# Kernel optimization log

Measured on AMD Instinct MI355X. Metric: run time of the kernel, lower is better.

## Reference

```python
import math
import jax
import jax.numpy as jnp
from jax import lax

D_MODEL = 1024
BATCH = 4
SEQ = 4096
DEPTH = 2

MEM_LEN = 256
EPS = 1e-6

MLA_HEADS = 4
MLA_Q_RANK = 256
MLA_KV_RANK = 128
MLA_NOPE = 128
MLA_ROPE = 64
MLA_V = 128
MLA_QK = MLA_NOPE + MLA_ROPE
ROPE_THETA = 10000.0
Q_BLOCK = 128

HG_HEADS = 4
HG_DK = 128
HG_DV = 128
HG_KW = HG_HEADS * HG_DK
HG_VW = HG_HEADS * HG_DV
HG_CHUNK = 64

S5_WIDTH = 512
S5_GROUP = 16
S5_GROUPS = S5_WIDTH // S5_GROUP
S5_STATE = 64

RW_HEADS = 8
RW_HEAD = 64
RW_WIDTH = RW_HEADS * RW_HEAD
RW_DECAY_LORA = 64
RW_AAA_LORA = 64
RW_GATE_LORA = 128
RW_MV_LORA = 32
RW_GN_EPS = 64e-5
RW_COLS = 3 * RW_WIDTH + RW_DECAY_LORA + RW_AAA_LORA + RW_GATE_LORA

N_BRANCH = 4
BRANCH_WIDTH = 512

X_HEADS = 4
X_HEAD_DIM = D_MODEL // X_HEADS

D_FF = 2816
CONV_W = 3

COL_SIZES = (MLA_Q_RANK, MLA_KV_RANK, MLA_ROPE,
             HG_KW, HG_KW, HG_VW, HG_VW,
             S5_WIDTH,
             RW_COLS,
             N_BRANCH * D_MODEL)
P_IN = MLA_Q_RANK + MLA_KV_RANK + MLA_ROPE + 2 * HG_KW + 2 * HG_VW + S5_WIDTH + RW_COLS + N_BRANCH * D_MODEL
RW_SIZES = (RW_WIDTH, RW_WIDTH, RW_WIDTH, RW_DECAY_LORA, RW_AAA_LORA, RW_GATE_LORA)


def split_cols(t, sizes):
    out, start = [], 0
    for n in sizes:
        out.append(t[..., start:start + n])
        start += n
    return out


def rmsnorm(x, g, eps=EPS):
    xf = x.astype(jnp.float32)
    y = xf * lax.rsqrt(jnp.mean(xf * xf, axis=-1, keepdims=True) + eps)
    return (y * g.astype(jnp.float32)).astype(x.dtype)


def rope_tables(positions):
    half = MLA_ROPE // 2
    inv_freq = ROPE_THETA ** (-jnp.arange(half, dtype=jnp.float32) / half)
    ang = positions.astype(jnp.float32)[..., None] * inv_freq
    return jnp.cos(ang), jnp.sin(ang)


def apply_rope(t, cos, sin):
    half = t.shape[-1] // 2
    t1, t2 = t[..., :half], t[..., half:]
    cos = cos.astype(t.dtype)
    sin = sin.astype(t.dtype)
    return jnp.concatenate([t1 * cos - t2 * sin, t1 * sin + t2 * cos], axis=-1)


def mla(cq, ckv, k_rope, cos, sin, q_norm, w_uq, kv_norm, w_ukv):
    B, S, _ = cq.shape
    H = MLA_HEADS
    q = (rmsnorm(cq, q_norm) @ w_uq).reshape(B, S, H, MLA_QK)
    kv = (rmsnorm(ckv, kv_norm) @ w_ukv).reshape(B, S, H, MLA_NOPE + MLA_V)
    q = jnp.concatenate([q[..., :MLA_NOPE],
                         apply_rope(q[..., MLA_NOPE:], cos[:, :, None], sin[:, :, None])], axis=-1)
    k_pe = apply_rope(k_rope, cos, sin)
    k = jnp.concatenate([kv[..., :MLA_NOPE],
                         jnp.broadcast_to(k_pe[:, :, None, :], (B, S, H, MLA_ROPE))], axis=-1)
    v = kv[..., MLA_NOPE:]
    q, k, v = (t.transpose(0, 2, 1, 3) for t in (q, k, v))
    nb = S // Q_BLOCK
    q_blocks = q.reshape(B, H, nb, Q_BLOCK, MLA_QK).transpose(2, 0, 1, 3, 4)
    k_pos = jnp.arange(S)
    scale = MLA_QK ** -0.5

    def one_block(args):
        qb, i = args
        s = jnp.einsum('bhqd,bhkd->bhqk', qb, k).astype(jnp.float32) * scale
        q_pos = i * Q_BLOCK + jnp.arange(Q_BLOCK)
        s = jnp.where(k_pos[None, :] <= q_pos[:, None], s, -jnp.inf)
        p = jax.nn.softmax(s, axis=-1).astype(v.dtype)
        return jnp.einsum('bhqk,bhkd->bhqd', p, v)

    o = lax.map(one_block, (q_blocks, jnp.arange(nb)))
    return o.transpose(1, 0, 3, 2, 4).reshape(B, S, H * MLA_V)


def hgrn2(qc, fc, ic, gc, lb, o_norm):
    B, S, _ = qc.shape
    H, C = HG_HEADS, HG_CHUNK
    f = lb + (1.0 - lb) * jax.nn.sigmoid(fc.astype(jnp.float32))
    logf = jnp.log(f)
    k = 1.0 - f

    def chunks(t, d):
        return t.astype(jnp.float32).reshape(B, S // C, C, H, d).transpose(1, 0, 3, 2, 4)

    xs = (chunks(qc, HG_DK), chunks(k, HG_DK), chunks(ic, HG_DV), chunks(logf, HG_DK))
    causal = jnp.tril(jnp.ones((C, C), dtype=bool))

    def step(state, inp):
        q, kk, v, lf = inp
        b = jnp.cumsum(lf, axis=2)
        diff = jnp.where(causal[:, :, None], b[:, :, :, None, :] - b[:, :, None, :, :], -jnp.inf)
        att = jnp.einsum('bhtk,bhsk,bhtsk->bhts', q, kk, jnp.exp(diff))
        o = (jnp.einsum('bhts,bhsv->bhtv', att, v)
             + jnp.einsum('bhtk,bhkv->bhtv', q * jnp.exp(b), state))
        b_last = b[:, :, -1:, :]
        state = (state * jnp.exp(b_last)[:, :, 0, :, None]
                 + jnp.einsum('bhsk,bhsv->bhkv', kk * jnp.exp(b_last - b), v))
        return state, o

    s0 = jnp.zeros((B, H, HG_DK, HG_DV), jnp.float32)
    _, o = lax.scan(step, s0, xs)
    o = o.transpose(1, 0, 3, 2, 4).reshape(B, S, H, HG_DV)
    o = o * lax.rsqrt(jnp.mean(o * o, axis=-1, keepdims=True) + EPS) * o_norm.astype(jnp.float32).reshape(H, HG_DV)
    o = o.reshape(B, S, HG_VW) * jax.nn.sigmoid(gc.astype(jnp.float32))
    return o.astype(qc.dtype)


def s5(u, A_re, A_im, log_step, B_re, B_im, C_re, C_im, D, w_glu, b_glu):
    Bn, S, _ = u.shape
    G, N = S5_GROUPS, S5_STATE
    f32 = jnp.float32
    uf = u.astype(f32).reshape(Bn, S, G, S5_GROUP)
    a_re = jnp.minimum(A_re.astype(f32), -1e-4)
    a_im = A_im.astype(f32)
    dt = jnp.exp(log_step.astype(f32))[:, None]
    mag = jnp.exp(dt * a_re)
    ab_re = mag * jnp.cos(dt * a_im)
    ab_im = mag * jnp.sin(dt * a_im)
    den = a_re * a_re + a_im * a_im
    z_re = ((ab_re - 1.0) * a_re + ab_im * a_im) / den
    z_im = (ab_im * a_re - (ab_re - 1.0) * a_im) / den
    Br, Bi = B_re.astype(f32), B_im.astype(f32)
    bb_re = z_re[..., None] * Br - z_im[..., None] * Bi
    bb_im = z_re[..., None] * Bi + z_im[..., None] * Br
    bu_re = jnp.einsum('bsgc,gnc->bsgn', uf, bb_re)
    bu_im = jnp.einsum('bsgc,gnc->bsgn', uf, bb_im)
    a_re_s = jnp.broadcast_to(ab_re[None, None], (Bn, S, G, N))
    a_im_s = jnp.broadcast_to(ab_im[None, None], (Bn, S, G, N))

    def combine(e1, e2):
        a1r, a1i, b1r, b1i = e1
        a2r, a2i, b2r, b2i = e2
        return (a2r * a1r - a2i * a1i,
                a2r * a1i + a2i * a1r,
                a2r * b1r - a2i * b1i + b2r,
                a2r * b1i + a2i * b1r + b2i)

    _, _, x_re, x_im = lax.associative_scan(combine, (a_re_s, a_im_s, bu_re, bu_im), axis=1)
    y = (jnp.einsum('bsgn,gcn->bsgc', x_re, C_re.astype(f32))
         - jnp.einsum('bsgn,gcn->bsgc', x_im, C_im.astype(f32)))
    y = y.reshape(Bn, S, S5_WIDTH) + D.astype(f32) * u.astype(f32)
    z = jax.nn.gelu(y)
    out = z * jax.nn.sigmoid(z @ w_glu.astype(f32) + b_glu.astype(f32))
    return out.astype(u.dtype)


def token_shift_mix(t, mu):
    prev = jnp.pad(t, ((0, 0), (1, 0), (0, 0)))[:, :-1]
    return t + (prev - t) * mu


def rwkv7(m, h, v_first, vres, w0, w_up, a0, a_up, g_up, k_k, k_a, r_k, ln_w, ln_b):
    B, S, _ = m.shape
    f32 = jnp.float32
    r, k, v, wd, ad, gd = split_cols(m, RW_SIZES)
    w_log = -jax.nn.softplus(-(w0 + jnp.tanh(wd) @ w_up)) - 0.5
    decay = jnp.exp(-jnp.exp(w_log.astype(f32)))
    a = jax.nn.sigmoid(a0 + ad @ a_up)
    g = jax.nn.sigmoid(gd) @ g_up
    if vres is not None:
        v_down, v_up, v_bias = vres
        v = v + (v_first - v) * jax.nn.sigmoid(v_bias + (h @ v_down) @ v_up)
    v_out = v

    def heads(t):
        return t.astype(f32).reshape(B, S, RW_HEADS, RW_HEAD)

    kk = heads(k * k_k)
    kk = kk * lax.rsqrt(jnp.sum(kk * kk, axis=-1, keepdims=True) + 1e-12)
    a_h = heads(a)
    k_a_h = k_a.astype(f32).reshape(RW_HEADS, RW_HEAD)
    k_h = heads(k) * (1.0 + (a_h - 1.0) * k_a_h)
    r_h, v_h, w_h = heads(r), heads(v), heads(decay)

    def step(st, inp):
        r_t, k_t, v_t, w_t, kk_t, a_t = inp
        sa = jnp.einsum('bhvk,bhk->bhv', st, -kk_t)
        st = (st * w_t[:, :, None, :] + sa[..., None] * (kk_t * a_t)[:, :, None, :]
              + v_t[..., None] * k_t[:, :, None, :])
        return st, jnp.einsum('bhvk,bhk->bhv', st, r_t)

    xs = tuple(t.transpose(1, 0, 2, 3) for t in (r_h, k_h, v_h, w_h, kk, a_h))
    s0 = jnp.zeros((B, RW_HEADS, RW_HEAD, RW_HEAD), f32)
    _, y = lax.scan(step, s0, xs)
    y = y.transpose(1, 0, 2, 3)
    mu = jnp.mean(y, axis=-1, keepdims=True)
    var = jnp.mean((y - mu) ** 2, axis=-1, keepdims=True)
    y = ((y - mu) * lax.rsqrt(var + RW_GN_EPS)).reshape(B, S, RW_WIDTH) * ln_w.astype(f32) + ln_b.astype(f32)
    bonus = jnp.sum(r_h * k_h * r_k.astype(f32), axis=-1, keepdims=True) * v_h
    y = (y + bonus.reshape(B, S, RW_WIDTH)) * g.astype(f32)
    return y.astype(m.dtype), v_out


def cross_attn(hq, hm, w_q, w_kv, w_o):
    B, S, D = hq.shape
    M = hm.shape[1]
    q = (hq @ w_q).reshape(B, S, X_HEADS, X_HEAD_DIM)
    kv = (hm @ w_kv).reshape(B, M, 2, X_HEADS, X_HEAD_DIM)
    k, v = kv[:, :, 0], kv[:, :, 1]
    s = jnp.einsum('bshd,bmhd->bhsm', q, k).astype(jnp.float32) * (X_HEAD_DIM ** -0.5)
    p = jax.nn.softmax(s, axis=-1).astype(v.dtype)
    o = jnp.einsum('bhsm,bmhd->bshd', p, v).reshape(B, S, D)
    return o @ w_o


def conv_ffn(h, w_gate_up, conv_w, conv_b, w_down):
    gu = h @ w_gate_up
    gate, up = gu[..., :D_FF], gu[..., D_FF:]
    gate = lax.conv_general_dilated(gate, conv_w[:, None, :].astype(gate.dtype), window_strides=(1,),
                                    padding=[(CONV_W - 1, 0)], dimension_numbers=('NWC', 'WIO', 'NWC'),
                                    feature_group_count=D_FF) + conv_b
# ... rest of the reference not shown
```

## Files before the change

### kernel.hip

```cpp
#include <hip/hip_runtime.h>
#include <hip/hip_cooperative_groups.h>
#include <cstdio>
#include <cstdint>
namespace cg = cooperative_groups;

typedef unsigned short bf16_t;
using bf16x8 = __attribute__((ext_vector_type(8))) short;
using s16x4 = __attribute__((ext_vector_type(4))) short;
using f32x4 = __attribute__((ext_vector_type(4))) float;
using f32x16 = __attribute__((ext_vector_type(16))) float;
using u32x4 = __attribute__((ext_vector_type(4))) unsigned;
#define DI __device__ __forceinline__

constexpr int T_ALL = 16384, SEQ = 4096, DM = 1024, TH = 8192;
constexpr int P_IN = 8896, GATE_OFF = 4800;
constexpr int PLD = 4864;
constexpr int PC_HG = 512, PC_S5 = 2560, PC_RW = 3072;
constexpr int D_FF = 2816;

constexpr size_t al256(size_t x) { return (x + 255) & ~(size_t)255; }
constexpr size_t OFF_WIN = 0;
constexpr size_t OFF_WQ = OFF_WIN + al256((size_t)P_IN * 1024 * 2);
constexpr size_t OFF_WBR = OFF_WQ + al256((size_t)768 * 256 * 2);
constexpr size_t OFF_WOUT = OFF_WBR + al256((size_t)4 * 1024 * 512 * 2);
// ... 38 lines not shown

constexpr int SMEM_BYTES = 73728;

struct Params {
  const float* in[51];
  const int* pos;
  float* out;
  char* ws;
};

DI bf16_t f2bf(float x) { unsigned u = __float_as_uint(x); u += 0x7fffu + ((u >> 16) & 1u); return (bf16_t)(u >> 16); }
DI float bf2f(bf16_t b) { return __uint_as_float(((unsigned)b) << 16); }
DI unsigned pack2(float a, float b) { return (unsigned)f2bf(a) | ((unsigned)f2bf(b) << 16); }
DI float bflo(unsigned u) { return __uint_as_float(u << 16); }
DI float bfhi(unsigned u) { return __uint_as_float(u & 0xffff0000u); }
DI float sigm(float x) { return __builtin_amdgcn_rcpf(1.f + __expf(-x)); }
template <int CTRL> DI float dppf(float v) {
  return __builtin_bit_cast(float, __builtin_amdgcn_update_dpp(0, __builtin_bit_cast(int, v), CTRL, 0xf, 0xf, false));
}
DI float red8(float v) { v += dppf<0xB1>(v); v += dppf<0x4E>(v); v += dppf<0x141>(v); return v; }
DI float red16(float v) { v = red8(v); v += dppf<0x140>(v); return v; }
DI int TID() { int t = threadIdx.x; asm volatile("" : "+v"(t)); return t; }
#define PHASE_IDS const int tid = TID(); const int lane = tid & 63, wave = tid >> 6; (void)lane; (void)wave;
DI float wave_sum(float v) { for (int o = 32; o > 0; o >>= 1) v += __shfl_xor(v, o); return v; }


#define XB_TMO      128
#define XB_XCNT(j)  (256  + 64 * (j))
#define XB_XSUB(j)  (1280 + 64 * (j))
#define XB_XGEN(j)  (2304 + 64 * (j))
#define XB_TOP      3328
#define XB_TOPGEN   3392
#define XCD_BAR_WORDS 3456
#define XB_SPIN_CAP (1u << 22)
#define LAS __attribute__((address_space(3)))
DI unsigned xb_ld(unsigned* p) { return __hip_atomic_load(p, __ATOMIC_RELAXED, __HIP_MEMORY_SCOPE_AGENT); }
DI unsigned xb_add(unsigned* p, unsigned v) { return __hip_atomic_fetch_add(p, v, __ATOMIC_RELAXED, __HIP_MEMORY_SCOPE_AGENT); }
DI unsigned xb_xcc_id() { return (unsigned)__builtin_amdgcn_s_getreg((3 << 11) | 20) & 0xFu; }
#define XB_SPIN(cond, bar) do { unsigned _sp = 0; while (cond) { __builtin_amdgcn_s_sleep(1); \
    if ((++_sp & 255u) == 0u) { if (xb_ld(&(bar)[XB_TMO])) break; if (_sp > XB_SPIN_CAP) { atomicAdd(&(bar)[XB_TMO], 1u); break; } } } } while (0)
struct XcdBarrier { unsigned* bar; unsigned x; volatile LAS unsigned* st; };
DI XcdBarrier xcd_barrier_post(unsigned* bar, volatile LAS unsigned* st) {
  XcdBarrier b; b.bar = bar; b.x = xb_xcc_id(); b.st = st;
  if (threadIdx.x == 0) (void)xb_add(&bar[XB_XCNT(b.x)], 1u);
  return b;
}
// ... 22 lines not shown
    const unsigned gen = old / nloc;
    if (old + 1u == (gen + 1u) * nloc) {
      __builtin_amdgcn_fence(__ATOMIC_RELEASE, "agent");
      asm volatile("s_waitcnt vmcnt(0)" ::: "memory");
      const unsigned og = xb_add(&bar[XB_TOP], 1u);
      const unsigned tg = og / nx;
      if (og + 1u == (tg + 1u) * nx) xb_add(&bar[XB_TOPGEN], 1u);
      else XB_SPIN(xb_ld(&bar[XB_TOPGEN]) == tg, bar);
      __builtin_amdgcn_fence(__ATOMIC_ACQUIRE, "agent");
      xb_add(&bar[XB_XGEN(b.x)], 1u);
      asm volatile("s_waitcnt vmcnt(0)" ::: "memory");
    } else {
      XB_SPIN(xb_ld(&bar[XB_XGEN(b.x)]) == gen, bar);
      __builtin_amdgcn_fence(__ATOMIC_ACQUIRE, "agent");
      asm volatile("s_waitcnt vmcnt(0)" ::: "memory");
    }
  }
  __syncthreads();
}

#define GLOAD16(dst, ptr) asm volatile("global_load_dwordx4 %0, %1, off" : "=v"(dst) : "v"(ptr))
template <int BN>
DI void gemm_acc(const bf16_t* __restrict__ A, int lda, const bf16_t* __restrict__ Bt, int ldb, int K, char* smem,
                 f32x4 (&acc)[4][BN / 32]) {
  constexpr int A_EL = 128 * 72, B_EL = BN * 72, BUF_EL = A_EL + B_EL;
  constexpr int NJ = BN / 32, BCH = BN / 32;
  bf16_t* sm = (bf16_t*)smem;
  const int tid = TID(), lane = tid & 63, wave = tid >> 6;
  const int wm = wave >> 1, wn = wave & 1, l16 = lane & 15, quad = lane >> 4;
  const int crow = tid >> 3, ccol = (tid & 7) * 8;
  u32x4 ra[4], rb[BCH];
  const bf16_t* Ap = A + (size_t)crow * lda + ccol;
  const bf16_t* Bp = Bt + (size_t)crow * ldb + ccol;
  const int nk = K >> 6;
#define GEMM_ISSUE(k0_)                                                                           \
  {                                                                                               \
    _Pragma("unroll") for (int i = 0; i < 4; ++i) GLOAD16(ra[i], Ap + (size_t)(32 * i) * lda + (k0_));   \
    _Pragma("unroll") for (int i = 0; i < BCH; ++i) GLOAD16(rb[i], Bp + (size_t)(32 * i) * ldb + (k0_)); \
  }
#define GEMM_LAND(buf_)                                                                           \
  {                                                                                               \
    if constexpr (BCH == 4)                                                                       \
      asm volatile("s_waitcnt vmcnt(0)" : "+v"(ra[0]), "+v"(ra[1]), "+v"(ra[2]), "+v"(ra[3]), "+v"(rb[0]), "+v"(rb[1]), "+v"(rb[2]), "+v"(rb[3])); \
    else                                                                                          \
      asm volatile("s_waitcnt vmcnt(0)" : "+v"(ra[0]), "+v"(ra[1]), "+v"(ra[2]), "+v"(ra[3]), "+v"(rb[0]), "+v"(rb[1])); \
    bf16_t* sa_ = sm + (buf_) * BUF_EL; bf16_t* sb_ = sa_ + A_EL;                                 \
    _Pragma("unroll") for (int i = 0; i < 4; ++i) *(u32x4*)(sa_ + (crow + 32 * i) * 72 + ccol) = ra[i];   \
    _Pragma("unroll") for (int i = 0; i < BCH; ++i) *(u32x4*)(sb_ + (crow + 32 * i) * 72 + ccol) = rb[i]; \
  }
  GEMM_ISSUE(0);
  GEMM_LAND(0);
  __syncthreads();
  for (int kt = 0; kt < nk; ++kt) {
    {
      const int k0 = ((kt + 1 < nk) ? (kt + 1) : kt) << 6;
      GEMM_ISSUE(k0);
    }
    __builtin_amdgcn_sched_barrier(0);
    {
      const bf16_t* sa = sm + (kt & 1) * BUF_EL; const bf16_t* sb = sa + A_EL;
#pragma unroll
      for (int ks = 0; ks < 2; ++ks) {
        bf16x8 a[4], b[NJ];
#pragma unroll
        for (int i = 0; i < 4; ++i) a[i] = *(const bf16x8*)(sa + (wm * 64 + i * 16 + l16) * 72 + ks * 32 + quad * 8);
#pragma unroll
        for (int j = 0; j < NJ; ++j) b[j] = *(const bf16x8*)(sb + (wn * (BN / 2) + j * 16 + l16) * 72 + ks * 32 + quad * 8);
#pragma unroll
        for (int i = 0; i < 4; ++i)
#pragma unroll
          for (int j = 0; j < NJ; ++j) acc[i][j] = __builtin_amdgcn_mfma_f32_16x16x32_bf16(b[j], a[i], acc[i][j], 0, 0, 0);
      }
    }
    __builtin_amdgcn_sched_barrier(0);
    GEMM_LAND((kt + 1) & 1);
    __syncthreads();
  }
#undef GEMM_ISSUE
#undef GEMM_LAND
}
template <int NJ> DI void zero_acc(f32x4 (&acc)[4][NJ]) {
#pragma unroll
  for (int i = 0; i < 4; ++i)
#pragma unroll
    for (int j = 0; j < NJ; ++j) acc[i][j] = f32x4{0.f, 0.f, 0.f, 0.f};
}
#define EPI_FOR(BN_)                                                                         \
  const int _t = TID(); const int _lane = _t & 63, _wave = _t >> 6;                              \
  const int _wm = _wave >> 1, _wn = _wave & 1, _l16 = _lane & 15, _quad = _lane >> 4;        \
  _Pragma("unroll") for (int i = 0; i < 4; ++i)                                              \
  _Pragma("unroll") for (int j = 0; j < (BN_) / 32; ++j)                                     \
  _Pragma("unroll") for (int r = 0; r < 4; ++r)
#define EPI_ROW (_wm * 64 + i * 16 + _l16)
#define EPI_COL(BN_) (_wn * ((BN_) / 2) + j * 16 + _quad * 4 + r)
#define EPI4_FOR(BN_)                                                                        \
  const int _t = TID(); const int _lane = _t & 63, _wave = _t >> 6;                          \
  const int _wm = _wave >> 1, _wn = _wave & 1, _l16 = _lane & 15, _quad = _lane >> 4;        \
  _Pragma("unroll") for (int i = 0; i < 4; ++i)                                              \
  _Pragma("unroll") for (int j = 0; j < (BN_) / 32; ++j)
#define EPI4_COL(BN_) (_wn * ((BN_) / 2) + j * 16 + _quad * 4)
DI uint2 pack4(f32x4 v) { uint2 o; o.x = pack2(v[0], v[1]); o.y = pack2(v[2], v[3]); return o; }
DI f32x4 unpack4(uint2 u) { return f32x4{bflo(u.x), bfhi(u.x), bflo(u.y), bfhi(u.y)}; }
// ... 118 lines not shown
        const bf16x8 pb = __builtin_bit_cast(bf16x8, uint4{pk[0], pk[1], pk[2], pk[3]});
#pragma unroll
        for (int d = 0; d < 4; ++d) {
          const bf16_t* vp = Vs + (d * 32 + ql) * 72 + kb * 32 + s2 * 16 + hh * 4;
          const s16x4 lo = *(const s16x4*)vp;
          const s16x4 hi = *(const s16x4*)(vp + 8);
          const bf16x8 av = __builtin_shufflevector(lo, hi, 0, 1, 2, 3, 4, 5, 6, 7);
          ot[d] = __builtin_amdgcn_mfma_f32_32x32x16_bf16(av, pb, ot[d], 0, 0, 0);
        }
      }
  }
  const float inv = 1.f / lrun;
#pragma unroll
  for (int d = 0; d < 4; ++d)
#pragma unroll
    for (int g4 = 0; g4 < 4; ++g4) {
      uint2 o; o.x = pack2(ot[d][4 * g4] * inv, ot[d][4 * g4 + 1] * inv); o.y = pack2(ot[d][4 * g4 + 2] * inv, ot[d][4 * g4 + 3] * inv);
      *(uint2*)(out + (size_t)qrow * ldo + d * 32 + 8 * g4 + 4 * hh) = o;
    }
}


template <int DQK, bool CAUSAL>
DI void attn_item_pf(const bf16_t* __restrict__ Q, int ldq, const bf16_t* __restrict__ Kp, int ldk, const bf16_t* __restrict__ VT, int ldvt,
                  int ntiles, int q0, bf16_t* __restrict__ out, int ldo, char* smem) {
  constexpr int KS = DQK + 8, NS = DQK / 16, KCH = DQK / 8;
  bf16_t* Ks = (bf16_t*)smem;
  bf16_t* Vs = Ks + 64 * KS;
  const int tid = TID(), lane = tid & 63, wave = tid >> 6, ql = lane & 31, hh = lane >> 5;
  const int qrow = q0 + wave * 32 + ql;
  bf16x8 bq[NS];
#pragma unroll
  for (int s = 0; s < NS; ++s) bq[s] = *(const bf16x8*)(Q + (size_t)qrow * ldq + s * 16 + hh * 8);
  f32x16 ot[4];
#pragma unroll
  for (int d = 0; d < 4; ++d)
#pragma unroll
    for (int i = 0; i < 16; ++i) ot[d][i] = 0.f;
  float mrun = -INFINITY, lrun = 0.f;
  constexpr int KR = KCH / 4;
  static_assert(KR == 6, "prefetch variant is written for DQK = 192");
  u32x4 kreg[KR], vreg[4];
  const unsigned kvoff = (unsigned)(((tid >> 2) * ldk + (tid & 3) * 8) * 2);
  const unsigned vvoff = (unsigned)(((tid >> 3) * ldvt + (tid & 7) * 8) * 2);
#define GLOADS(dst, voff, sbase) asm volatile("global_load_dwordx4 %0, %1, %2" : "=v"(dst) : "v"(voff), "s"(sbase))
#define ATT_ISSUE(kt_)                                                                                        \
  {                                                                                                           \
    _Pragma("unroll") for (int c0 = 0; c0 < KR; ++c0) GLOADS(kreg[c0], kvoff, Kp + (size_t)(kt_) * 64 * ldk + c0 * 32);   \
    _Pragma("unroll") for (int c0 = 0; c0 < 4; ++c0) GLOADS(vreg[c0], vvoff, VT + (size_t)(c0 * 32) * ldvt + (kt_) * 64); \
  }
#define ATT_LAND()                                                                                            \
  {                                                                                                           \
    asm volatile("s_waitcnt vmcnt(0)" : "+v"(kreg[0]), "+v"(kreg[1]), "+v"(kreg[2]), "+v"(kreg[3]), "+v"(kreg[4]), "+v"(kreg[5]), \
                 "+v"(vreg[0]), "+v"(vreg[1]), "+v"(vreg[2]), "+v"(vreg[3]));                                 \
    _Pragma("unroll") for (int c0 = 0; c0 < KR; ++c0) *(u32x4*)(Ks + (tid >> 2) * KS + ((tid & 3) + 4 * c0) * 8) = kreg[c0];   \
    _Pragma("unroll") for (int c0 = 0; c0 < 4; ++c0) *(u32x4*)(Vs + ((tid >> 3) + 32 * c0) * 72 + (tid & 7) * 8) = vreg[c0];   \
  }
  __syncthreads();
  ATT_ISSUE(0);
  ATT_LAND();
  __syncthreads();
  for (int kt = 0; kt < ntiles; ++kt) {
// ... 396 lines not shown
  for (int l = 0; l < 2; ++l) {
    {
      PHASE_IDS
      const float* w_in = p.in[4] + (size_t)l * 1024 * P_IN;
      transpose_all(w_in, P_IN, 1024, P_IN, Wt_in, bid, nb, smem);
      transpose_all(p.in[36] + (size_t)l * 512 * 1024, 1024, 512, 1024, Wt_br + (size_t)1 * 1024 * 512, bid, nb, smem);
      transpose_all(p.in[37] + (size_t)l * 512 * 1024, 1024, 512, 1024, Wt_br + (size_t)2 * 1024 * 512, bid, nb, smem);
      transpose_all(p.in[38] + (size_t)l * 512 * 1024, 1024, 512, 1024, Wt_br + (size_t)3 * 1024 * 512, bid, nb, smem);
      transpose_all(p.in[39] + (size_t)l * 1024 * 1024, 1024, 1024, 1024, Wt_out, bid, nb, smem);
      transpose_all(p.in[19] + (size_t)l * 512 * 512, 512, 512, 512, Wt_glu, bid, nb, smem);
      transpose_all(p.in[23] + (size_t)l * 64 * 512, 512, 64, 512, Wt_wup, bid, nb, smem);
      transpose_all(p.in[25] + (size_t)l * 64 * 512, 512, 64, 512, Wt_aup, bid, nb, smem);
      transpose_all(p.in[26] + (size_t)l * 128 * 512, 512, 128, 512, Wt_gup, bid, nb, smem);
      transpose_all(p.in[43] + (size_t)l * 1024 * 2048, 2048, 1024, 2048, Wt_xkv, bid, nb, smem);
      const int gtid = bid * 256 + tid, gsz = nb * 256;
      {
        const float* w_uq = p.in[6] + (size_t)l * 256 * 768;
        const float* w_ukv = p.in[8] + (size_t)l * 128 * 1024;
        for (int e = gtid; e < 768 * 256; e += gsz) {
          const int n = e >> 8, kq = e & 255, hh = n / 192, j = n % 192;
          float v;
          if (j >= 128) v = w_uq[kq * 768 + n];
          else {
            v = 0.f;
            const float* a = w_uq + kq * 768 + hh * 192;
            const float* b = w_ukv + j * 1024 + hh * 256;
            for (int d = 0; d < 128; ++d) v += a[d] * b[d];
          }
          Wt_q[e] = f2bf(v);
        }
        const float* w_bm = p.in[35] + (size_t)l * 512 * 1024;
        for (int e = gtid; e < 1024 * 512; e += gsz) {
          const int n = e & 1023, kk = e >> 10, hh = kk >> 7, j = kk & 127;
          const float* a = w_ukv + j * 1024 + hh * 256 + 128;
          float v = 0.f;
          for (int d = 0; d < 128; ++d) v += a[d] * w_bm[(size_t)(hh * 128 + d) * 1024 + n];
          Wt_br[(size_t)n * 512 + kk] = f2bf(v);
        }
        if (l == 1) {
          const float* vd = p.in[32];
          const float* vu = p.in[33];
          for (int e = gtid; e < 512 * 1024; e += gsz) {
            const int n = e & 511, kk = e >> 9;
            float v = 0.f;
            for (int r = 0; r < 32; ++r) v += vd[kk * 32 + r] * vu[r * 512 + n];
            Wt_v[(size_t)n * 1024 + kk] = f2bf(v);
          }
        }
      }
      {
        float* abp = (float*)(ws + OFF_S5AB);
        float* bbp = (float*)(ws + OFF_S5BB);
        for (int e = gtid; e < 2048; e += gsz) {
          const int g = e >> 6;
          const float are = fminf(p.in[11][l * 2048 + e], -1e-4f), aim = p.in[12][l * 2048 + e];
          const float dt = expf(p.in[13][l * 32 + g]);
          const float mag = expf(dt * are);
          const float abre = mag * cosf(dt * aim), abim = mag * sinf(dt * aim);
          const float den = are * are + aim * aim;
          const float zre = ((abre - 1.f) * are + abim * aim) / den;
          const float zim = (abim * are - (abre - 1.f) * aim) / den;
          abp[e * 2] = abre; abp[e * 2 + 1] = abim;
          const float* Br = p.in[14] + (size_t)l * 32768 + (size_t)e * 16;
          const float* Bi = p.in[15] + (size_t)l * 32768 + (size_t)e * 16;
          for (int c = 0; c < 16; ++c) {
            bbp[e * 32 + c] = zre * Br[c] - zim * Bi[c];
            bbp[e * 32 + 16 + c] = zre * Bi[c] + zim * Br[c];
          }
        }
      }
      if (l == 0) rmsnorm_rows(p.in[0], p.in[3], Hb, X, T_ALL, bid, nb);
      else rmsnorm_rows(X, p.in[3] + 1024, Hb, nullptr, T_ALL, bid, nb);
      rmsnorm_rows(p.in[1], p.in[41] + l * 1024, Hm, nullptr, 1024, bid, nb);
    }
    GSYNC();

    for (int half = 0; half < 2; ++half) {
      const bf16_t* Hh = Hb + (size_t)half * TH * 1024;
      {
        const int n1 = 64 * 38;
        const int n2 = (half == 0) ? 8 * 16 : 0;
        for (int u = bid; u < n1 + n2; u += nb) {
          f32x4 acc[4][4];
          zero_acc<4>(acc);
          if (u < n1) {
            int tm, tn; TILE_MAP(u, 64, tm, tn);
            gemm_acc<128>(Hh + (size_t)tm * 128 * 1024, 1024, Wt_in + (size_t)tn * 128 * 1024, 1024, 1024, smem, acc);
            EPI4_FOR(128) {
              const int row = tm * 128 + EPI_ROW, n = tn * 128 + EPI4_COL(128);
              if (n < GATE_OFF) {
                const int pc = (n < 448) ? n : n + 64;
                *(uint2*)(Pm + (size_t)row * PLD + pc) = pack4(acc[i][j]);
              }
            }
          } else {
            const int v = u - n1, tn = v % 16, tm = v / 16;
            gemm_acc<128>(Hm + (size_t)tm * 128 * 1024, 1024, Wt_xkv + (size_t)tn * 128 * 1024, 1024, 1024, smem, acc);
            EPI_FOR(128) {
              const int row = tm * 128 + EPI_ROW, n = tn * 128 + EPI_COL(128);
              const int b = row >> 8, m = row & 255, sel = n >> 10, hh = (n >> 8) & 3, d = n & 255;
              if (sel == 0) Kx[((size_t)(b * 4 + hh) * 256 + m) * 256 + d] = f2bf(acc[i][j][r]);
              else VxT[((size_t)(b * 4 + hh) * 256 + d) * 256 + m] = f2bf(acc[i][j][r]);
            }
          }
        }
      }
      GSYNC();
      {
      PHASE_IDS
        const float* qn = p.in[5] + l * 256;
// ... 122 lines not shown
                *(uint2*)(Pm + (size_t)row * PLD + PC_RW + 1024 + n) = pack4(acc[i][j]);
              }
            }
          } else {
            const int w2 = u - nq - 3 * nl, tn = w2 % 4, tm = w2 / 4;
            gemm_acc<128>(Hh + (size_t)tm * 128 * 1024, 1024, Wt_v + (size_t)tn * 128 * 1024, 1024, 1024, smem, acc);
            const float* vb = p.in[34];
            EPI4_FOR(128) {
              const int row = tm * 128 + EPI_ROW, n = tn * 128 + EPI4_COL(128);
              const float4 b4 = *(const float4*)(vb + n);
              const f32x4 lg = acc[i][j] + f32x4{b4.x, b4.y, b4.z, b4.w};
              const f32x4 vc = unpack4(*(const uint2*)(RKV + (size_t)row * 1536 + 1024 + n));
              const f32x4 vf = unpack4(*(const uint2*)(Vfirst + ((size_t)half * TH + row) * 512 + n));
              f32x4 o;
#pragma unroll
              for (int r = 0; r < 4; ++r) o[r] = vc[r] + (vf[r] - vc[r]) * sigm(lg[r]);
              *(uint2*)(RKV + (size_t)row * 1536 + 1024 + n) = pack4(o);
            }
          }
        }
      }
      GSYNC();
      {
        for (int u = bid; u < 64 + 64 + 16 + 256; u += nb) {
          if (u < 144) {
            __builtin_amdgcn_s_setprio(3);
            if (u < 64) rwkv_scan_unit(p, l, u, smem);
            else if (u < 128) hgrn_scan_unit(p, l, u - 64, smem);
            else s5_scan_unit(p, l, u - 128, smem);
            __builtin_amdgcn_s_setprio(0);
          } else {
            const int it = u - 144, qt = 31 - (it >> 3), bl = (it >> 2) & 1, hh = it & 3;
            attn_item_pf<192, true>(Qp + (size_t)bl * SEQ * 768 + hh * 192, 768, KVlat + (size_t)bl * SEQ * 192, 192,
                                 VTm + (size_t)bl * 128 * SEQ, SEQ, (qt * 128 + 128) / 64, qt * 128,
                                 Pm + (size_t)bl * SEQ * PLD + hh * 128, PLD, smem);
          }
        }
      }
      GSYNC();
      {
      PHASE_IDS
        const int nglu = 64 * 4;
        for (int u = bid; u < nglu; u += nb) {
          int tm, tn; TILE_MAP(u, 64, tm, tn);
          f32x4 acc[4][4];
          zero_acc<4>(acc);
          gemm_acc<128>(Zs5 + (size_t)tm * 128 * 512, 512, Wt_glu + (size_t)tn * 128 * 512, 512, 512, smem, acc);
          const float* bg = p.in[20] + l * 512;
          EPI4_FOR(128) {
            const int row = tm * 128 + EPI_ROW, n = tn * 128 + EPI4_COL(128);
            const f32x4 z = unpack4(*(const uint2*)(Zs5 + (size_t)row * 512 + n));
            const float4 b4 = *(const float4*)(bg + n);
            const f32x4 lg = acc[i][j] + f32x4{b4.x, b4.y, b4.z, b4.w};
            f32x4 o;
#pragma unroll
            for (int r = 0; r < 4; ++r) o[r] = z[r] * sigm(lg[r]);
            *(uint2*)(Pm + (size_t)row * PLD + PC_S5 + n) = pack4(o);
          }
// ... 47 lines not shown
            const uint4 ou = *(const uint4*)((const bf16_t*)(ws + R_OHG) + (size_t)tk * 512 + c0);
            const uint4 gu = *(const uint4*)(Pm + (size_t)tk * PLD + PC_HG + 1536 + c0);
            const unsigned oa[4] = {ou.x, ou.y, ou.z, ou.w}, ga[4] = {gu.x, gu.y, gu.z, gu.w};
            float o[8], ss = 0.f;
#pragma unroll
            for (int e = 0; e < 4; ++e) { o[2 * e] = bflo(oa[e]); o[2 * e + 1] = bfhi(oa[e]); }
#pragma unroll
            for (int e = 0; e < 8; ++e) ss += o[e] * o[e];
            ss = red16(ss);
            const float rs = rsqrtf(ss * (1.f / 128.f) + 1e-6f);
            float r8[8];
#pragma unroll
            for (int e = 0; e < 8; ++e) {
              const float gte = (e & 1) ? bfhi(ga[e >> 1]) : bflo(ga[e >> 1]);
              r8[e] = o[e] * rs * o_norm[c0 + e] * sigm(gte);
            }
            uint4 ov; ov.x = pack2(r8[0], r8[1]); ov.y = pack2(r8[2], r8[3]); ov.z = pack2(r8[4], r8[5]); ov.w = pack2(r8[6], r8[7]);
            *(uint4*)op = ov;
          }
        }
      }
      GSYNC();
      {
        for (int u = bid; u < 64 * 16; u += nb) {
          int tm, tn; TILE_MAP(u, 64, tm, tn);
          f32x4 yacc[4][2];
          zero_acc<2>(yacc);
#pragma unroll 1
          for (int m = 0; m < 4; ++m) {
            f32x4 ag[4][2];
            zero_acc<2>(ag);
            gemm_acc<64>(Hh + (size_t)tm * 128 * 1024, 1024, Wt_in + (size_t)(GATE_OFF + m * 1024 + tn * 64) * 1024, 1024, 1024, smem, ag);
#pragma unroll
            for (int i = 0; i < 4; ++i)
#pragma unroll
              for (int j = 0; j < 2; ++j)
#pragma unroll
                for (int r = 0; r < 4; ++r) ag[i][j][r] = sigm(ag[i][j][r]);
            f32x4 ao[4][2];
            zero_acc<2>(ao);
            const bf16_t* Ao; int lda;
            if (m == 0) { Ao = Pm; lda = PLD; }
            else if (m == 1) { Ao = Pm + PC_HG + 1024; lda = PLD; }
            else if (m == 2) { Ao = Pm + PC_S5; lda = PLD; }
            else { Ao = RKV; lda = 1536; }
            gemm_acc<64>(Ao + (size_t)tm * 128 * lda, lda, Wt_br + ((size_t)m * 1024 + tn * 64) * 512, 512, 512, smem, ao);
#pragma unroll
            for (int i = 0; i < 4; ++i)
#pragma unroll
              for (int j = 0; j < 2; ++j)
#pragma unroll
                for (int r = 0; r < 4; ++r) yacc[i][j][r] += ag[i][j][r] * ao[i][j][r];
          }
          {
            f32x4 (&acc)[4][2] = yacc;
            EPI4_FOR(64) {
              const int row = tm * 128 + EPI_ROW, n = tn * 64 + EPI4_COL(64);
              *(uint2*)(Ybr + (size_t)row * 1024 + n) = pack4(acc[i][j]);
            }
          }
        }
      }
      GSYNC();
      {
        for (int u = bid; u < 64 * 8; u += nb) {
          int tm, tn; TILE_MAP(u, 64, tm, tn);
          f32x4 acc[4][4];
          zero_acc<4>(acc);
          gemm_acc<128>(Ybr + (size_t)tm * 128 * 1024, 1024, Wt_out + (size_t)tn * 128 * 1024, 1024, 1024, smem, acc);
          EPI4_FOR(128) {
            const int row = half * TH + tm * 128 + EPI_ROW, n = tn * 128 + EPI4_COL(128);
            float4* xp = (float4*)(X + (size_t)row * 1024 + n);
            float4 xv = *xp; xv.x += acc[i][j][0]; xv.y += acc[i][j][1]; xv.z += acc[i][j][2]; xv.w += acc[i][j][3];
            *xp = xv;
          }
        }
      }
      GSYNC();
    }

    {
      transpose_all(p.in[42] + (size_t)l * 1024 * 1024, 1024, 1024, 1024, Wt_xq, bid, nb, smem);
      transpose_all(p.in[44] + (size_t)l * 1024 * 1024, 1024, 1024, 1024, Wt_xo, bid, nb, smem);
      transpose_all(p.in[46] + (size_t)l * 1024 * 5632, 5632, 1024, 5632, Wt_gu, bid, nb, smem);
      transpose_all(p.in[49] + (size_t)l * 2816 * 1024, 1024, 2816, 1024, Wt_down, bid, nb, smem);
      rmsnorm_rows(X, p.in[40] + l * 1024, Hb, nullptr, T_ALL, bid, nb);
    }
    GSYNC();
    {
      const float qs = 0.0625f * LOG2E;
      for (int u = bid; u < 128 * 8; u += nb) {
        int tm, tn; TILE_MAP(u, 128, tm, tn);
        f32x4 acc[4][4];
        zero_acc<4>(acc);
        gemm_acc<128>(Hb + (size_t)tm * 128 * 1024, 1024, Wt_xq + (size_t)tn * 128 * 1024, 1024, 1024, smem, acc);
        EPI4_FOR(128) {
          const int row = tm * 128 + EPI_ROW, n = tn * 128 + EPI4_COL(128);
          *(uint2*)(Qx + (size_t)row * 1024 + n) = pack4(acc[i][j] * qs);
        }
      }
    }
    GSYNC();
    {
      for (int u = bid; u < 1024; u += nb) {
        const int dvh = u & 1, hh = (u >> 1) & 3, qt = (u >> 3) & 31, b = u >> 8;
        attn_item<256, false>(Qx + (size_t)b * SEQ * 1024 + hh * 256, 1024, Kx + (size_t)(b * 4 + hh) * 65536, 256,
                              VxT + (size_t)(b * 4 + hh) * 65536 + (size_t)dvh * 128 * 256, 256, 4, qt * 128,
                              Ox + (size_t)b * SEQ * 1024 + hh * 256 + dvh * 128, 1024, smem);
      }
    }
    GSYNC();
    {
      for (int u = bid; u < 128 * 8; u += nb) {
        int tm, tn; TILE_MAP(u, 128, tm, tn);
        f32x4 acc[4][4];
        zero_acc<4>(acc);
        gemm_acc<128>(Ox + (size_t)tm * 128 * 1024, 1024, Wt_xo + (size_t)tn * 128 * 1024, 1024, 1024, smem, acc);
        EPI4_FOR(128) {
          const int row = tm * 128 + EPI_ROW, n = tn * 128 + EPI4_COL(128);
          float4* xp = (float4*)(X + (size_t)row * 1024 + n);
          float4 xv = *xp; xv.x += acc[i][j][0]; xv.y += acc[i][j][1]; xv.z += acc[i][j][2]; xv.w += acc[i][j][3];
          *xp = xv;
        }
      }
    }
    GSYNC();
    rmsnorm_rows(X, p.in[45] + l * 1024, Hb, nullptr, T_ALL, bid, nb);
    GSYNC();
    for (int half = 0; half < 2; ++half) {
      const bf16_t* Hh = Hb + (size_t)half * TH * 1024;
      for (int u = bid; u < 64 * 44; u += nb) {
        int tm, tn; TILE_MAP(u, 64, tm, tn);
        f32x4 acc[4][4];
        zero_acc<4>(acc);
        gemm_acc<128>(Hh + (size_t)tm * 128 * 1024, 1024, Wt_gu + (size_t)tn * 128 * 1024, 1024, 1024, smem, acc);
        EPI4_FOR(128) {
          const int row = tm * 128 + EPI_ROW, n = tn * 128 + EPI4_COL(128);
          *(uint2*)(GU + (size_t)row * 5632 + n) = pack4(acc[i][j]);
        }
      }
      GSYNC();
      {
      PHASE_IDS
        const float* cw = p.in[47] + (size_t)l * 3 * D_FF;
        const float* cb = p.in[48] + (size_t)l * D_FF;
        for (int e = bid * 256 + tid; e < TH * 352; e += nb * 256) {
          const int tk = e / 352, c0 = (e % 352) * 8;
          const int s = tk & (SEQ - 1);
          const bf16_t* gp = GU + (size_t)tk * 5632 + c0;
          const uint4 g2 = *(const uint4*)gp;
          uint4 g1 = uint4{0, 0, 0, 0}, g0 = uint4{0, 0, 0, 0};
          if (s >= 1) g1 = *(const uint4*)(gp - 5632);
          if (s >= 2) g0 = *(const uint4*)(gp - 2 * 5632);
          const uint4 uu = *(const uint4*)(gp + D_FF);
          const unsigned a2[4] = {g2.x, g2.y, g2.z, g2.w}, a1[4] = {g1.x, g1.y, g1.z, g1.w}, a0[4] = {g0.x, g0.y, g0.z, g0.w};
          const unsigned au[4] = {uu.x, uu.y, uu.z, uu.w};
          float o[8];
#pragma unroll
          for (int q = 0; q < 8; ++q) {
            const bool hi = q & 1;
            const float x2 = hi ? bfhi(a2[q >> 1]) : bflo(a2[q >> 1]);
            const float x1 = hi ? bfhi(a1[q >> 1]) : bflo(a1[q >> 1]);
            const float x0 = hi ? bfhi(a0[q >> 1]) : bflo(a0[q >> 1]);
            const float up = hi ? bfhi(au[q >> 1]) : bflo(au[q >> 1]);
            const int c = c0 + q;
            const float gv = cw[c] * x0 + cw[D_FF + c] * x1 + cw[2 * D_FF + c] * x2 + cb[c];
            o[q] = gv * sigm(gv) * up;
          }
          uint4 ov; ov.x = pack2(o[0], o[1]); ov.y = pack2(o[2], o[3]); ov.z = pack2(o[4], o[5]); ov.w = pack2(o[6], o[7]);
          *(uint4*)(GU + (size_t)tk * 5632 + D_FF + c0) = ov;
        }
      }
      GSYNC();
      for (int u = bid; u < 64 * 8; u += nb) {
        int tm, tn; TILE_MAP(u, 64, tm, tn);
        f32x4 acc[4][4];
        zero_acc<4>(acc);
        gemm_acc<128>(GU + (size_t)tm * 128 * 5632 + D_FF, 5632, Wt_down + (size_t)tn * 128 * 2816, 2816, 2816, smem, acc);
        EPI4_FOR(128) {
          const int row = half * TH + tm * 128 + EPI_ROW, n = tn * 128 + EPI4_COL(128);
          float4* xp = (float4*)(X + (size_t)row * 1024 + n);
          float4 xv = *xp; xv.x += acc[i][j][0]; xv.y += acc[i][j][1]; xv.z += acc[i][j][2]; xv.w += acc[i][j][3];
          *xp = xv;
        }
      }
      GSYNC();
    }
  }

  {
      PHASE_IDS
    const float* g = p.in[50];
    for (int r = bid * 4 + wave; r < T_ALL; r += nb * 4) {
      float4* xr = (float4*)(X + (size_t)r * 1024);
      float4 v[4]; float ss = 0.f;
#pragma unroll
      for (int i = 0; i < 4; ++i) { v[i] = xr[lane + 64 * i]; ss += v[i].x * v[i].x + v[i].y * v[i].y + v[i].z * v[i].z + v[i].w * v[i].w; }
      ss = wave_sum(ss);
      const float rs = rsqrtf(ss * (1.f / 1024.f) + 1e-6f);
#pragma unroll
      for (int i = 0; i < 4; ++i) {
// ... 31 lines not shown
```

Baseline: 6.489 ms.

## Prefetch next GEMM tile across tile boundaries and rebalance the scan/attention schedule

The GEMM main loop now issues the first K-slab of the next tile, or of the next chained GEMM in the branch-merge phase, during the last iteration of the current tile. A running buffer parity is carried between calls so the prologue load and its barrier can be skipped. This removes the pipeline bubble at each tile start across all persistent GEMM loops. The mixer phase also gets an explicit block-to-work assignment that pairs attention items for a 512-block grid, and the weight-folding loops are vectorised with float4. The change adds register pressure and cross-call state, and it relies on the shared-memory double buffer staying consistent between GEMMs.

```diff
diff --git a/kernel.hip b/kernel.hip
--- a/kernel.hip
+++ b/kernel.hip
@@ -84,6 +84,11 @@
 DI float red16(float v) { v = red8(v); v += dppf<0x140>(v); return v; }
 DI int TID() { int t = threadIdx.x; asm volatile("" : "+v"(t)); return t; }
 #define PHASE_IDS const int tid = TID(); const int lane = tid & 63, wave = tid >> 6; (void)lane; (void)wave;
+DI const bf16_t* uniform_ptr(const bf16_t* p) {
+  const unsigned long long v = (unsigned long long)p;
+  const unsigned lo = __builtin_amdgcn_readfirstlane((unsigned)v), hi = __builtin_amdgcn_readfirstlane((unsigned)(v >> 32));
+  return (const bf16_t*)(((unsigned long long)hi << 32) | lo);
+}
 DI float wave_sum(float v) { for (int o = 32; o > 0; o >>= 1) v += __shfl_xor(v, o); return v; }
 
 
@@ -152,7 +157,8 @@
 #define GLOAD16(dst, ptr) asm volatile("global_load_dwordx4 %0, %1, off" : "=v"(dst) : "v"(ptr))
 template <int BN>
 DI void gemm_acc(const bf16_t* __restrict__ A, int lda, const bf16_t* __restrict__ Bt, int ldb, int K, char* smem,
-                 f32x4 (&acc)[4][BN / 32]) {
+                 f32x4 (&acc)[4][BN / 32], const bf16_t* __restrict__ An, int ldan, const bf16_t* __restrict__ Bn, int ldbn,
+                 bool pre, int& par) {
   constexpr int A_EL = 128 * 72, B_EL = BN * 72, BUF_EL = A_EL + B_EL;
   constexpr int NJ = BN / 32, BCH = BN / 32;
   bf16_t* sm = (bf16_t*)smem;
@@ -162,11 +168,13 @@
   u32x4 ra[4], rb[BCH];
   const bf16_t* Ap = A + (size_t)crow * lda + ccol;
   const bf16_t* Bp = Bt + (size_t)crow * ldb + ccol;
+  const bf16_t* Apn = An + (size_t)crow * ldan + ccol;
+  const bf16_t* Bpn = Bn + (size_t)crow * ldbn + ccol;
   const int nk = K >> 6;
-#define GEMM_ISSUE(k0_)                                                                           \
+#define GEMM_ISSUE(ap_, sa_, bp_, sb_)                                                            \
   {                                                                                               \
-    _Pragma("unroll") for (int i = 0; i < 4; ++i) GLOAD16(ra[i], Ap + (size_t)(32 * i) * lda + (k0_));   \
-    _Pragma("unroll") for (int i = 0; i < BCH; ++i) GLOAD16(rb[i], Bp + (size_t)(32 * i) * ldb + (k0_)); \
+    _Pragma("unroll") for (int i = 0; i < 4; ++i) GLOAD16(ra[i], (ap_) + (size_t)(32 * i) * (sa_));      \
+    _Pragma("unroll") for (int i = 0; i < BCH; ++i) GLOAD16(rb[i], (bp_) + (size_t)(32 * i) * (sb_));    \
   }
 #define GEMM_LAND(buf_)                                                                           \
   {                                                                                               \
@@ -178,17 +186,22 @@
     _Pragma("unroll") for (int i = 0; i < 4; ++i) *(u32x4*)(sa_ + (crow + 32 * i) * 72 + ccol) = ra[i];   \
     _Pragma("unroll") for (int i = 0; i < BCH; ++i) *(u32x4*)(sb_ + (crow + 32 * i) * 72 + ccol) = rb[i]; \
   }
-  GEMM_ISSUE(0);
-  GEMM_LAND(0);
-  __syncthreads();
+  if (!pre) {
+    GEMM_ISSUE(Ap, lda, Bp, ldb);
+    GEMM_LAND(par);
+    __syncthreads();
+  }
   for (int kt = 0; kt < nk; ++kt) {
     {
-      const int k0 = ((kt + 1 < nk) ? (kt + 1) : kt) << 6;
-      GEMM_ISSUE(k0);
+      const bool inner = (kt + 1 < nk);
+      const bf16_t* ap = inner ? Ap + ((kt + 1) << 6) : Apn;
+      const bf16_t* bp = inner ? Bp + ((kt + 1) << 6) : Bpn;
+      const int sa = inner ? lda : ldan, sb = inner ? ldb : ldbn;
+      GEMM_ISSUE(ap, sa, bp, sb);
     }
     __builtin_amdgcn_sched_barrier(0);
     {
-      const bf16_t* sa = sm + (kt & 1) * BUF_EL; const bf16_t* sb = sa + A_EL;
+      const bf16_t* sa = sm + ((par + kt) & 1) * BUF_EL; const bf16_t* sb = sa + A_EL;
 #pragma unroll
       for (int ks = 0; ks < 2; ++ks) {
         bf16x8 a[4], b[NJ];
@@ -203,11 +216,18 @@
       }
     }
     __builtin_amdgcn_sched_barrier(0);
-    GEMM_LAND((kt + 1) & 1);
+    GEMM_LAND((par + kt + 1) & 1);
     __syncthreads();
   }
+  par = (par + nk) & 1;
 #undef GEMM_ISSUE
 #undef GEMM_LAND
+}
+template <int BN>
+DI void gemm_acc(const bf16_t* __restrict__ A, int lda, const bf16_t* __restrict__ Bt, int ldb, int K, char* smem,
+                 f32x4 (&acc)[4][BN / 32]) {
+  int par = 0;
+  gemm_acc<BN>(A, lda, Bt, ldb, K, smem, acc, A, lda, Bt, ldb, false, par);
 }
 template <int NJ> DI void zero_acc(f32x4 (&acc)[4][NJ]) {
 #pragma unroll
@@ -372,7 +392,7 @@
 
 
 template <int DQK, bool CAUSAL>
-DI void attn_item_pf(const bf16_t* __restrict__ Q, int ldq, const bf16_t* __restrict__ Kp, int ldk, const bf16_t* __restrict__ VT, int ldvt,
+DI void attn_item_pf(const bf16_t* __restrict__ Q, int ldq, const bf16_t* Kp, int ldk, const bf16_t* VT, int ldvt,
                   int ntiles, int q0, bf16_t* __restrict__ out, int ldo, char* smem) {
   constexpr int KS = DQK + 8, NS = DQK / 16, KCH = DQK / 8;
   bf16_t* Ks = (bf16_t*)smem;
@@ -388,6 +408,7 @@
 #pragma unroll
     for (int i = 0; i < 16; ++i) ot[d][i] = 0.f;
   float mrun = -INFINITY, lrun = 0.f;
+  Kp = uniform_ptr(Kp); VT = uniform_ptr(VT);
   constexpr int KR = KCH / 4;
   static_assert(KR == 6, "prefetch variant is written for DQK = 192");
   u32x4 kreg[KR], vreg[4];
@@ -830,10 +851,12 @@
           float v;
           if (j >= 128) v = w_uq[kq * 768 + n];
           else {
-            v = 0.f;
-            const float* a = w_uq + kq * 768 + hh * 192;
-            const float* b = w_ukv + j * 1024 + hh * 256;
-            for (int d = 0; d < 128; ++d) v += a[d] * b[d];
+            const float4* a = (const float4*)(w_uq + kq * 768 + hh * 192);
+            const float4* b = (const float4*)(w_ukv + j * 1024 + hh * 256);
+            float v0 = 0.f, v1 = 0.f, v2 = 0.f, v3 = 0.f;
+#pragma unroll 8
+            for (int d = 0; d < 32; ++d) { const float4 x = a[d], y = b[d]; v0 += x.x * y.x; v1 += x.y * y.y; v2 += x.z * y.z; v3 += x.w * y.w; }
+            v = (v0 + v1) + (v2 + v3);
           }
           Wt_q[e] = f2bf(v);
         }
@@ -841,18 +864,29 @@
         for (int e = gtid; e < 1024 * 512; e += gsz) {
           const int n = e & 1023, kk = e >> 10, hh = kk >> 7, j = kk & 127;
           const float* a = w_ukv + j * 1024 + hh * 256 + 128;
-          float v = 0.f;
-          for (int d = 0; d < 128; ++d) v += a[d] * w_bm[(size_t)(hh * 128 + d) * 1024 + n];
-          Wt_br[(size_t)n * 512 + kk] = f2bf(v);
+          const float* bcol = w_bm + (size_t)(hh * 128) * 1024 + n;
+          float v0 = 0.f, v1 = 0.f, v2 = 0.f, v3 = 0.f;
+#pragma unroll 4
+          for (int d = 0; d < 128; d += 4) {
+            const float4 x = *(const float4*)(a + d);
+            v0 += x.x * bcol[(size_t)(d + 0) * 1024]; v1 += x.y * bcol[(size_t)(d + 1) * 1024];
+            v2 += x.z * bcol[(size_t)(d + 2) * 1024]; v3 += x.w * bcol[(size_t)(d + 3) * 1024];
+          }
+          Wt_br[(size_t)n * 512 + kk] = f2bf((v0 + v1) + (v2 + v3));
         }
         if (l == 1) {
           const float* vd = p.in[32];
           const float* vu = p.in[33];
           for (int e = gtid; e < 512 * 1024; e += gsz) {
             const int n = e & 511, kk = e >> 9;
-            float v = 0.f;
-            for (int r = 0; r < 32; ++r) v += vd[kk * 32 + r] * vu[r * 512 + n];
-            Wt_v[(size_t)n * 1024 + kk] = f2bf(v);
+            float v0 = 0.f, v1 = 0.f, v2 = 0.f, v3 = 0.f;
+#pragma unroll
+            for (int r = 0; r < 32; r += 4) {
+              const float4 x = *(const float4*)(vd + kk * 32 + r);
+              v0 += x.x * vu[(r + 0) * 512 + n]; v1 += x.y * vu[(r + 1) * 512 + n];
+              v2 += x.z * vu[(r + 2) * 512 + n]; v3 += x.w * vu[(r + 3) * 512 + n];
+            }
+            Wt_v[(size_t)n * 1024 + kk] = f2bf((v0 + v1) + (v2 + v3));
           }
         }
       }
@@ -888,12 +922,15 @@
       {
         const int n1 = 64 * 38;
         const int n2 = (half == 0) ? 8 * 16 : 0;
+        int par = 0;
         for (int u = bid; u < n1 + n2; u += nb) {
           f32x4 acc[4][4];
           zero_acc<4>(acc);
           if (u < n1) {
             int tm, tn; TILE_MAP(u, 64, tm, tn);
-            gemm_acc<128>(Hh + (size_t)tm * 128 * 1024, 1024, Wt_in + (size_t)tn * 128 * 1024, 1024, 1024, smem, acc);
+            int tmn = tm, tnn = tn; if (u + nb < n1) TILE_MAP(u + nb, 64, tmn, tnn);
+            gemm_acc<128>(Hh + (size_t)tm * 128 * 1024, 1024, Wt_in + (size_t)tn * 128 * 1024, 1024, 1024, smem, acc,
+                          Hh + (size_t)tmn * 128 * 1024, 1024, Wt_in + (size_t)tnn * 128 * 1024, 1024, u != bid, par);
             EPI4_FOR(128) {
               const int row = tm * 128 + EPI_ROW, n = tn * 128 + EPI4_COL(128);
               if (n < GATE_OFF) {
@@ -1062,7 +1099,18 @@
       }
       GSYNC();
       {
-        for (int u = bid; u < 64 + 64 + 16 + 256; u += nb) {
+        int first, count, step;
+        if (nb == 512) {
+          if (bid < 144) { first = bid; count = 1; step = 0; }
+          else {
+            int pi = -1;
+            if (bid < 256) pi = bid - 144; else if (bid >= 400 && bid < 416) pi = 112 + (bid - 400);
+            first = 144 + pi; count = (pi >= 0) ? 2 : 0; step = 255 - 2 * pi;
+          }
+        } else { first = bid; step = nb; count = (bid < 400) ? (400 - bid + nb - 1) / nb : 0; }
+#pragma unroll 1
+        for (int q = 0; q < count; ++q) {
+          const int u = first + q * step;
           if (u < 144) {
             __builtin_amdgcn_s_setprio(3);
             if (u < 64) rwkv_scan_unit(p, l, u, smem);
@@ -1072,8 +1120,8 @@
           } else {
             const int it = u - 144, qt = 31 - (it >> 3), bl = (it >> 2) & 1, hh = it & 3;
             attn_item_pf<192, true>(Qp + (size_t)bl * SEQ * 768 + hh * 192, 768, KVlat + (size_t)bl * SEQ * 192, 192,
-                                 VTm + (size_t)bl * 128 * SEQ, SEQ, (qt * 128 + 128) / 64, qt * 128,
-                                 Pm + (size_t)bl * SEQ * PLD + hh * 128, PLD, smem);
+                                    VTm + (size_t)bl * 128 * SEQ, SEQ, (qt * 128 + 128) / 64, qt * 128,
+                                    Pm + (size_t)bl * SEQ * PLD + hh * 128, PLD, smem);
           }
         }
       }
@@ -1167,15 +1215,29 @@
       }
       GSYNC();
       {
+        int par6 = 0;
+        auto brA = [&](int m, int tm_, int& lda_) -> const bf16_t* {
+          const bf16_t* Ao;
+          if (m == 0) { Ao = Pm; lda_ = PLD; }
+          else if (m == 1) { Ao = Pm + PC_HG + 1024; lda_ = PLD; }
+          else if (m == 2) { Ao = Pm + PC_S5; lda_ = PLD; }
+          else { Ao = RKV; lda_ = 1536; }
+          return Ao + (size_t)tm_ * 128 * lda_;
+        };
         for (int u = bid; u < 64 * 16; u += nb) {
           int tm, tn; TILE_MAP(u, 64, tm, tn);
+          const bool has_next = (u + nb < 64 * 16);
+          int tmn = tm, tnn = tn; if (has_next) TILE_MAP(u + nb, 64, tmn, tnn);
           f32x4 yacc[4][2];
           zero_acc<2>(yacc);
 #pragma unroll 1
           for (int m = 0; m < 4; ++m) {
             f32x4 ag[4][2];
             zero_acc<2>(ag);
-            gemm_acc<64>(Hh + (size_t)tm * 128 * 1024, 1024, Wt_in + (size_t)(GATE_OFF + m * 1024 + tn * 64) * 1024, 1024, 1024, smem, ag);
+            int ldo; const bf16_t* Ao = brA(m, tm, ldo);
+            const bf16_t* Bo = Wt_br + ((size_t)m * 1024 + tn * 64) * 512;
+            gemm_acc<64>(Hh + (size_t)tm * 128 * 1024, 1024, Wt_in + (size_t)(GATE_OFF + m * 1024 + tn * 64) * 1024, 1024, 1024, smem, ag,
+                         Ao, ldo, Bo, 512, !(m == 0 && u == bid), par6);
 #pragma unroll
             for (int i = 0; i < 4; ++i)
 #pragma unroll
@@ -1184,12 +1246,12 @@
                 for (int r = 0; r < 4; ++r) ag[i][j][r] = sigm(ag[i][j][r]);
             f32x4 ao[4][2];
             zero_acc<2>(ao);
-            const bf16_t* Ao; int lda;
-            if (m == 0) { Ao = Pm; lda = PLD; }
-            else if (m == 1) { Ao = Pm + PC_HG + 1024; lda = PLD; }
-            else if (m == 2) { Ao = Pm + PC_S5; lda = PLD; }
-            else { Ao = RKV; lda = 1536; }
-            gemm_acc<64>(Ao + (size_t)tm * 128 * lda, lda, Wt_br + ((size_t)m * 1024 + tn * 64) * 512, 512, 512, smem, ao);
+            const int mn = (m < 3) ? m + 1 : 0;
+            const int tmx = (m < 3) ? tm : tmn, tnx = (m < 3) ? tn : tnn;
+            const bool self = (m == 3) && !has_next;
+            const bf16_t* An = self ? Ao : Hh + (size_t)tmx * 128 * 1024;
+            const bf16_t* Bn = self ? Bo : Wt_in + (size_t)(GATE_OFF + mn * 1024 + tnx * 64) * 1024;
+            gemm_acc<64>(Ao, ldo, Bo, 512, 512, smem, ao, An, self ? ldo : 1024, Bn, self ? 512 : 1024, true, par6);
 #pragma unroll
             for (int i = 0; i < 4; ++i)
 #pragma unroll
@@ -1208,11 +1270,14 @@
       }
       GSYNC();
       {
+        int par = 0;
         for (int u = bid; u < 64 * 8; u += nb) {
           int tm, tn; TILE_MAP(u, 64, tm, tn);
+          int tmn = tm, tnn = tn; if (u + nb < 64 * 8) TILE_MAP(u + nb, 64, tmn, tnn);
           f32x4 acc[4][4];
           zero_acc<4>(acc);
-          gemm_acc<128>(Ybr + (size_t)tm * 128 * 1024, 1024, Wt_out + (size_t)tn * 128 * 1024, 1024, 1024, smem, acc);
+          gemm_acc<128>(Ybr + (size_t)tm * 128 * 1024, 1024, Wt_out + (size_t)tn * 128 * 1024, 1024, 1024, smem, acc,
+                        Ybr + (size_t)tmn * 128 * 1024, 1024, Wt_out + (size_t)tnn * 128 * 1024, 1024, u != bid, par);
           EPI4_FOR(128) {
             const int row = half * TH + tm * 128 + EPI_ROW, n = tn * 128 + EPI4_COL(128);
             float4* xp = (float4*)(X + (size_t)row * 1024 + n);
@@ -1234,11 +1299,14 @@
     GSYNC();
     {
       const float qs = 0.0625f * LOG2E;
+      int par = 0;
       for (int u = bid; u < 128 * 8; u += nb) {
         int tm, tn; TILE_MAP(u, 128, tm, tn);
+        int tmn = tm, tnn = tn; if (u + nb < 128 * 8) TILE_MAP(u + nb, 128, tmn, tnn);
         f32x4 acc[4][4];
         zero_acc<4>(acc);
-        gemm_acc<128>(Hb + (size_t)tm * 128 * 1024, 1024, Wt_xq + (size_t)tn * 128 * 1024, 1024, 1024, smem, acc);
+        gemm_acc<128>(Hb + (size_t)tm * 128 * 1024, 1024, Wt_xq + (size_t)tn * 128 * 1024, 1024, 1024, smem, acc,
+                      Hb + (size_t)tmn * 128 * 1024, 1024, Wt_xq + (size_t)tnn * 128 * 1024, 1024, u != bid, par);
         EPI4_FOR(128) {
           const int row = tm * 128 + EPI_ROW, n = tn * 128 + EPI4_COL(128);
           *(uint2*)(Qx + (size_t)row * 1024 + n) = pack4(acc[i][j] * qs);
@@ -1256,11 +1324,14 @@
     }
     GSYNC();
     {
+      int par = 0;
       for (int u = bid; u < 128 * 8; u += nb) {
         int tm, tn; TILE_MAP(u, 128, tm, tn);
+        int tmn = tm, tnn = tn; if (u + nb < 128 * 8) TILE_MAP(u + nb, 128, tmn, tnn);
         f32x4 acc[4][4];
         zero_acc<4>(acc);
-        gemm_acc<128>(Ox + (size_t)tm * 128 * 1024, 1024, Wt_xo + (size_t)tn * 128 * 1024, 1024, 1024, smem, acc);
+        gemm_acc<128>(Ox + (size_t)tm * 128 * 1024, 1024, Wt_xo + (size_t)tn * 128 * 1024, 1024, 1024, smem, acc,
+                      Ox + (size_t)tmn * 128 * 1024, 1024, Wt_xo + (size_t)tnn * 128 * 1024, 1024, u != bid, par);
         EPI4_FOR(128) {
           const int row = tm * 128 + EPI_ROW, n = tn * 128 + EPI4_COL(128);
           float4* xp = (float4*)(X + (size_t)row * 1024 + n);
@@ -1274,11 +1345,14 @@
     GSYNC();
     for (int half = 0; half < 2; ++half) {
       const bf16_t* Hh = Hb + (size_t)half * TH * 1024;
+      int par13 = 0;
       for (int u = bid; u < 64 * 44; u += nb) {
         int tm, tn; TILE_MAP(u, 64, tm, tn);
+        int tmn = tm, tnn = tn; if (u + nb < 64 * 44) TILE_MAP(u + nb, 64, tmn, tnn);
         f32x4 acc[4][4];
         zero_acc<4>(acc);
-        gemm_acc<128>(Hh + (size_t)tm * 128 * 1024, 1024, Wt_gu + (size_t)tn * 128 * 1024, 1024, 1024, smem, acc);
+        gemm_acc<128>(Hh + (size_t)tm * 128 * 1024, 1024, Wt_gu + (size_t)tn * 128 * 1024, 1024, 1024, smem, acc,
+                      Hh + (size_t)tmn * 128 * 1024, 1024, Wt_gu + (size_t)tnn * 128 * 1024, 1024, u != bid, par13);
         EPI4_FOR(128) {
           const int row = tm * 128 + EPI_ROW, n = tn * 128 + EPI4_COL(128);
           *(uint2*)(GU + (size_t)row * 5632 + n) = pack4(acc[i][j]);
@@ -1317,11 +1391,14 @@
         }
       }
       GSYNC();
+      int par15 = 0;
       for (int u = bid; u < 64 * 8; u += nb) {
         int tm, tn; TILE_MAP(u, 64, tm, tn);
+        int tmn = tm, tnn = tn; if (u + nb < 64 * 8) TILE_MAP(u + nb, 64, tmn, tnn);
         f32x4 acc[4][4];
         zero_acc<4>(acc);
-        gemm_acc<128>(GU + (size_t)tm * 128 * 5632 + D_FF, 5632, Wt_down + (size_t)tn * 128 * 2816, 2816, 2816, smem, acc);
+        gemm_acc<128>(GU + (size_t)tm * 128 * 5632 + D_FF, 5632, Wt_down + (size_t)tn * 128 * 2816, 2816, 2816, smem, acc,
+                      GU + (size_t)tmn * 128 * 5632 + D_FF, 5632, Wt_down + (size_t)tnn * 128 * 2816, 2816, u != bid, par15);
         EPI4_FOR(128) {
           const int row = half * TH + tm * 128 + EPI_ROW, n = tn * 128 + EPI4_COL(128);
           float4* xp = (float4*)(X + (size_t)row * 1024 + n);
```

Result: faster. 6.143 ms (-5.3%).
